# Performance work log

Hardware: AMD Instinct MI355X
Metric: run time of the kernel (lower is better)

The kernel has to match this reference:

```python
"""Hybrid parallel-head-group backbone block for a latent diffusion / flow-matching generator.

Each layer: adaLN modulation -> RMSNorm -> one combined input projection whose columns feed three head groups
(multi-head latent attention with 2-D axial rotary key, 2-D neighbourhood attention with relative position bias,
Fourier token mixing) -> concatenation -> one output projection -> gated residual; then adaLN -> RMSNorm -> gated
MLP with centred depthwise convolution -> gated residual. Context tokens are an un-noised prefix processed by the
same weights (modulated by c_ctx), reading only context tokens; latent tokens read latent + context tokens.

Inputs: x (BATCH, SEQ, D_MODEL), c (BATCH, D_MODEL), ctx (BATCH, CTX_LEN, D_MODEL), c_ctx (D_MODEL,),
per-layer weights stacked on a leading DEPTH axis, g_final (D_MODEL,).
Output: latent stream (BATCH, SEQ, D_MODEL).
"""
import jax, jax.numpy as jnp
from jax import lax
import numpy as np

D_MODEL = 2048
BATCH = 4
SEQ = 4096
DEPTH = 2

GRID_W = 64
CTX_LEN = 256
EPS = 1e-6

MLA_HEADS = 8
MLA_NOPE = 128
MLA_ROPE = 64
MLA_V = 128
MLA_Q_RANK = 512
MLA_KV_RANK = 512
MLA_SCALE = (MLA_NOPE + MLA_ROPE) ** -0.5
ROPE_BASE = 10000.0

NA_HEADS = 4
NA_HEAD_DIM = 128
NA_KH = 8
NA_KW = 16
NA_SCALE = NA_HEAD_DIM ** -0.5

FN_GROUPS = 4
FN_CH = 128

MLA_WIDTH = MLA_HEADS * MLA_V
NA_WIDTH = NA_HEADS * NA_HEAD_DIM
FN_WIDTH = FN_GROUPS * FN_CH
MIX_WIDTH = MLA_WIDTH + NA_WIDTH + FN_WIDTH
IN_SPLITS = (MLA_Q_RANK, MLA_KV_RANK, MLA_ROPE, NA_WIDTH, NA_WIDTH, NA_WIDTH, FN_WIDTH)
IN_COLS = sum(IN_SPLITS)

D_FF = 5632
CONV_W = 3
Q_BLOCK = 128


def rmsnorm(x, g):
    xf = x.astype(jnp.float32)
    y = xf * lax.rsqrt(jnp.mean(xf * xf, axis=-1, keepdims=True) + EPS)
    return (y * g.astype(jnp.float32)).astype(x.dtype)


def split_columns(u):
    offs = np.cumsum(IN_SPLITS)[:-1].tolist()
    return jnp.split(u, offs, axis=-1)


def axial_angles(rows, cols):
    n = MLA_ROPE // 4
    freqs = ROPE_BASE ** (-jnp.arange(n, dtype=jnp.float32) / n)
    ang_r = rows.astype(jnp.float32)[:, None, None] * freqs
    ang_c = cols.astype(jnp.float32)[:, None, None] * freqs
    return ang_r, ang_c


def rotate(x, ang):
    n = x.shape[-1] // 2
    x1, x2 = x[..., :n], x[..., n:]
    cos, sin = jnp.cos(ang).astype(x.dtype), jnp.sin(ang).astype(x.dtype)
    return jnp.concatenate([x1 * cos - x2 * sin, x2 * cos + x1 * sin], axis=-1)


def axial_rope(x, ang_r, ang_c):
    h = x.shape[-1] // 2
    return jnp.concatenate([rotate(x[..., :h], ang_r), rotate(x[..., h:], ang_c)], axis=-1)


def mla_qkv(c_q, c_kv, k_r, g_q, w_uq, g_kv, w_ukv, angles):
    B, L, _ = c_q.shape
    q = (rmsnorm(c_q, g_q) @ w_uq).reshape(B, L, MLA_HEADS, MLA_NOPE + MLA_ROPE)
    kv = (rmsnorm(c_kv, g_kv) @ w_ukv).reshape(B, L, MLA_HEADS, MLA_NOPE + MLA_V)
    q_nope, q_rope = q[..., :MLA_NOPE], q[..., MLA_NOPE:]
    k_nope, v = kv[..., :MLA_NOPE], kv[..., MLA_NOPE:]
    k_rope = k_r[:, :, None, :]
    if angles is not None:
        q_rope = axial_rope(q_rope, *angles)
        k_rope = axial_rope(k_rope, *angles)
    q = jnp.concatenate([q_nope, q_rope], axis=-1)
    k = jnp.concatenate([k_nope, jnp.broadcast_to(k_rope, (B, L, MLA_HEADS, MLA_ROPE))], axis=-1)
    return q, k, v


def blocked_attention(q, k, v, scale):
    B, L, H, dq = q.shape
    dv = v.shape[-1]
    nb = L // Q_BLOCK
    qb = q.reshape(B, nb, Q_BLOCK, H, dq).transpose(1, 0, 2, 3, 4)

    def one_block(qi):
        s = jnp.einsum('bqhd,bkhd->bhqk', qi, k, preferred_element_type=jnp.float32) * scale
        p = jax.nn.softmax(s, axis=-1).astype(v.dtype)
        return jnp.einsum('bhqk,bkhd->bqhd', p, v)

    o = lax.map(one_block, qb)
    return o.transpose(1, 0, 2, 3, 4).reshape(B, L, H * dv)


def neighborhood_attention(q, k, v, k_ctx, v_ctx, rpb):
    B, S, H, d = q.shape
    rows = S // GRID_W
    kh = min(NA_KH, rows)
    qg = q.reshape(B, rows, GRID_W, H, d)
    kg = k.reshape(B, rows, GRID_W, H, d)
    vg = v.reshape(B, rows, GRID_W, H, d)
    w_idx = jnp.arange(GRID_W)
    col_start = jnp.clip(w_idx - NA_KW // 2, 0, GRID_W - NA_KW)
    col_idx = col_start[:, None] + jnp.arange(NA_KW)
    rel_col = col_idx - w_idx[:, None] + (NA_KW - 1)
    nwin = kh * NA_KW

    def one_row(r):
        rs = jnp.clip(r - kh // 2, 0, rows - kh)
        q_r = lax.dynamic_index_in_dim(qg, r, axis=1, keepdims=False)
        k_rows = lax.dynamic_slice_in_dim(kg, rs, kh, axis=1)
        v_rows = lax.dynamic_slice_in_dim(vg, rs, kh, axis=1)
        k_win = k_rows[:, :, col_idx]
        v_win = v_rows[:, :, col_idx]
        rel_row = rs + jnp.arange(kh) - r + (NA_KH - 1)
        bias = rpb[:, rel_row[None, :, None], rel_col[:, None, :]]
        s_win = jnp.einsum('bwhd,bawjhd->bhwaj', q_r, k_win, preferred_element_type=jnp.float32) * NA_SCALE
        s_win = s_win + bias.astype(jnp.float32)
        s_ctx = jnp.einsum('bwhd,bchd->bhwc', q_r, k_ctx, preferred_element_type=jnp.float32) * NA_SCALE
        s = jnp.concatenate([s_win.reshape(B, H, GRID_W, nwin), s_ctx], axis=-1)
        p = jax.nn.softmax(s, axis=-1).astype(v.dtype)
        p_win = p[..., :nwin].reshape(B, H, GRID_W, kh, NA_KW)
        p_ctx = p[..., nwin:]
        return (jnp.einsum('bhwaj,bawjhd->bwhd', p_win, v_win)
                + jnp.einsum('bhwc,bchd->bwhd', p_ctx, v_ctx))

    o = lax.map(one_row, jnp.arange(rows))
    return o.transpose(1, 0, 2, 3, 4).reshape(B, S, H * d)


def fourier_mix(f, w_fnet):
    B, L, _ = f.shape
    fg = f.reshape(B, L, FN_GROUPS, FN_CH).astype(jnp.float32)
    spec = jnp.fft.fft2(fg, axes=(1, 3), norm='ortho').real.astype(f.dtype)
    return jnp.einsum('blgc,gcd->blgd', spec, w_fnet).reshape(B, L, FN_WIDTH)


def conv_ffn(h, w_up, conv_w, conv_b, w_down):
    L = h.shape[1]
    u = h @ w_up
    up = jnp.pad(u, ((0, 0), (CONV_W // 2, CONV_W // 2), (0, 0)))
    u = sum(up[:, j:j + L] * conv_w[j] for j in range(CONV_W)) + conv_b
    gate, val = jnp.split(u, 2, axis=-1)
    return (jax.nn.silu(gate) * val) @ w_down


def heads(t, n_heads):
    B, L, _ = t.shape
    return t.reshape(B, L, n_heads, -1)


def setup_inputs(seed: int = 0) -> dict:
    key = jax.random.key(seed)
    ks = jax.random.split(key, 24)
    D = D_MODEL

    def nrm(k, shape, scale):
        return jax.random.normal(k, shape, jnp.float32) * scale

    return {
        'x': nrm(ks[0], (BATCH, SEQ, D), 1.0),
        'c': nrm(ks[1], (BATCH, D), 1.0),
        'ctx': nrm(ks[2], (BATCH, CTX_LEN, D), 1.0),
        'c_ctx': nrm(ks[3], (D,), 1.0),
        'w_mod': nrm(ks[4], (DEPTH, D, 6 * D), D ** -0.5),
        'b_mod': nrm(ks[5], (DEPTH, 6 * D), 0.02),
        'g_attn': 1.0 + nrm(ks[6], (DEPTH, D), 0.02),
        'g_ffn': 1.0 + nrm(ks[7], (DEPTH, D), 0.02),
        'w_in': nrm(ks[8], (DEPTH, D, IN_COLS), D ** -0.5),
        'g_q': 1.0 + nrm(ks[9], (DEPTH, MLA_Q_RANK), 0.02),
        'w_uq': nrm(ks[10], (DEPTH, MLA_Q_RANK, MLA_HEADS * (MLA_NOPE + MLA_ROPE)), MLA_Q_RANK ** -0.5),
        'g_kv': 1.0 + nrm(ks[11], (DEPTH, MLA_KV_RANK), 0.02),
        'w_ukv': nrm(ks[12], (DEPTH, MLA_KV_RANK, MLA_HEADS * (MLA_NOPE + MLA_V)), MLA_KV_RANK ** -0.5),
        'na_rpb': nrm(ks[13], (DEPTH, NA_HEADS, 2 * NA_KH - 1, 2 * NA_KW - 1), 0.1),
        'w_fnet': nrm(ks[14], (DEPTH, FN_GROUPS, FN_CH, FN_CH), FN_CH ** -0.5),
        'w_out': nrm(ks[15], (DEPTH, MIX_WIDTH, D), MIX_WIDTH ** -0.5),
        'w_up': nrm(ks[16], (DEPTH, D, 2 * D_FF), D ** -0.5),
        'conv_w': nrm(ks[17], (DEPTH, CONV_W, 2 * D_FF), CONV_W ** -0.5),
        'conv_b': nrm(ks[18], (DEPTH, 2 * D_FF), 0.02),
        'w_down': nrm(ks[19], (DEPTH, D_FF, D), D_FF ** -0.5),
        'g_final': 1.0 + nrm(ks[20], (D,), 0.02),
    }


def reference(x, c, ctx, c_ctx, w_mod, b_mod, g_attn, g_ffn, w_in, g_q, w_uq, g_kv, w_ukv,
              na_rpb, w_fnet, w_out, w_up, conv_w, conv_b, w_down, g_final):
    S = x.shape[1]
    pos = jnp.arange(S)
    angles = axial_angles(pos // GRID_W, pos % GRID_W)
    xc = ctx
    mod_in = jax.nn.silu(c)
    modc_in = jax.nn.silu(c_ctx)

    for l in range(DEPTH):
        ctx_out = l < DEPTH - 1
        sh1, sc1, gt1, sh2, sc2, gt2 = jnp.split((mod_in @ w_mod[l] + b_mod[l])[:, None, :], 6, axis=-1)
        csh1, csc1, cgt1, csh2, csc2, cgt2 = jnp.split(modc_in @ w_mod[l] + b_mod[l], 6, axis=-1)

        h = rmsnorm(x, g_attn[l]) * (1 + sc1) + sh1
        hc = rmsnorm(xc, g_attn[l]) * (1 + csc1) + csh1
        cq, ckv, kr, qn, kn, vn, f = split_columns(h @ w_in[l])
        cq_c, ckv_c, kr_c, qn_c, kn_c, vn_c, f_c = split_columns(hc @ w_in[l])

        q_m, k_m, v_m = mla_qkv(cq, ckv, kr, g_q[l], w_uq[l], g_kv[l], w_ukv[l], angles)
        q_mc, k_mc, v_mc = mla_qkv(cq_c, ckv_c, kr_c, g_q[l], w_uq[l], g_kv[l], w_ukv[l], None)
        o_mla = blocked_attention(q_m, jnp.concatenate([k_m, k_mc], axis=1),
                                  jnp.concatenate([v_m, v_mc], axis=1), MLA_SCALE)
        kn_c, vn_c = heads(kn_c, NA_HEADS), heads(vn_c, NA_HEADS)
        o_na = neighborhood_attention(heads(qn, NA_HEADS), heads(kn, NA_HEADS), heads(vn, NA_HEADS),
                                      kn_c, vn_c, na_rpb[l])
        o_fn = fourier_mix(f, w_fnet[l])
        x = x + gt1 * (jnp.concatenate([o_mla, o_na, o_fn], axis=-1) @ w_out[l])

        if ctx_out:
            o_mla_c = blocked_attention(q_mc, k_mc, v_mc, MLA_SCALE)
            o_na_c = blocked_attention(heads(qn_c, NA_HEADS), kn_c, vn_c, NA_SCALE)
            o_fn_c = fourier_mix(f_c, w_fnet[l])
            xc = xc + cgt1 * (jnp.concatenate([o_mla_c, o_na_c, o_fn_c], axis=-1) @ w_out[l])

        h2 = rmsnorm(x, g_ffn[l]) * (1 + sc2) + sh2
        x = x + gt2 * conv_ffn(h2, w_up[l], conv_w[l], conv_b[l], w_down[l])
        if ctx_out:
            h2c = rmsnorm(xc, g_ffn[l]) * (1 + csc2) + csh2
            xc = xc + cgt2 * conv_ffn(h2c, w_up[l], conv_w[l], conv_b[l], w_down[l])

    return rmsnorm(x, g_final)
```

## Files before the change

kernel.hip:

```cpp
#include <hip/hip_runtime.h>
#include <hip/hip_cooperative_groups.h>
#include <cstdio>
namespace cg = cooperative_groups;

#define LAS __attribute__((address_space(3)))
#define GAS __attribute__((address_space(1)))
template <class T> __device__ __forceinline__ T* as_global(T* p) { return p; }
#define DI __device__ __forceinline__
typedef unsigned short bf16_t;
typedef short bf16x8 __attribute__((ext_vector_type(8)));
typedef short s16x4 __attribute__((ext_vector_type(4)));
typedef float f32x4 __attribute__((ext_vector_type(4)));
typedef float f32x2 __attribute__((ext_vector_type(2)));
typedef float f32x16 __attribute__((ext_vector_type(16)));
typedef unsigned u32x4 __attribute__((ext_vector_type(4)));
typedef unsigned u32x2 __attribute__((ext_vector_type(2)));
typedef __bf16 bfv2 __attribute__((ext_vector_type(2)));

constexpr int D = 2048, NB = 4, SEQ = 4096, CTXL = 256, ML = NB * SEQ, MC = NB * CTXL, MT = ML + MC;
constexpr int INC = 3136, UC = 3328;
constexpr int U_CQ = 0, U_CKV = 512, U_QN = 1024, U_KN = 1536, U_VN = 2048, U_F = 2560, U_KR = 3072;
constexpr int DFF = 5632, KEYS = SEQ + CTXL;
constexpr size_t DO_DFT = 0, DO_DFTC = (size_t)4096 * 4096, DO_FF = DO_DFTC + 256 * 512;
static_assert((DO_FF + (size_t)(ML + MC) * 1024) * 2 <= (size_t)ML * 2048 * 4, "d_out scratch");
constexpr float EPS = 1e-6f, LOG2E = 1.4426950408889634f;
constexpr int NT = 512;
constexpr int LDS_BYTES = 136 * 1024;

constexpr size_t al(size_t x) { return (x + 255) & ~(size_t)255; }
constexpr size_t WS_WIN = 0;
constexpr size_t WS_WUQ = WS_WIN + al((size_t)2 * UC * D * 2);
constexpr size_t WS_WUKV = WS_WUQ + al((size_t)2 * 1536 * 512 * 2);
constexpr size_t WS_WOUT = WS_WUKV + al((size_t)2 * 4096 * 512 * 2);
constexpr size_t WS_WUP = WS_WOUT + al((size_t)2 * D * D * 2);
constexpr size_t WS_WDN = WS_WUP + al((size_t)2 * 2 * DFF * D * 2);
constexpr size_t WS_WC = WS_WDN + al((size_t)2 * D * DFF * 2);
constexpr size_t WS_DFTC = WS_WC + al((size_t)2 * 1024 * 1024 * 2);
constexpr size_t WS_TRIG = WS_DFTC + al((size_t)256 * 512 * 2);
constexpr size_t WS_ROPE = WS_TRIG + al(4096 * 8);
constexpr size_t WS_MOD = WS_ROPE + al(64 * 16 * 8);
constexpr size_t WS_CTR = WS_MOD + al((size_t)2 * 5 * 12288 * 4);
constexpr size_t WS_X = WS_CTR + 256;
constexpr size_t WS_H = WS_X + al((size_t)MT * D * 4);
constexpr size_t H_ROWS = 1 + MT + 256;
constexpr size_t WS_CAT = WS_H + al(H_ROWS * D * 2);
constexpr size_t WS_YTC = WS_CAT + al((size_t)MT * D * 2);
constexpr size_t WS_U = WS_YTC + al((size_t)2048 * 512 * 2);
constexpr size_t WS_SSQ = WS_U + al((size_t)MT * UC * 2);
constexpr size_t WS_Q = WS_SSQ + al((size_t)MT * 16 * 4);
constexpr size_t WS_KN = WS_Q + al((size_t)MT * 1536 * 2);
constexpr size_t WS_VT = WS_KN + al((size_t)MT * 1024 * 2);
constexpr size_t WS_VNT = WS_VT + al((size_t)32 * 128 * KEYS * 2);
constexpr size_t WS_YT = WS_VNT + al((size_t)16 * 128 * KEYS * 2);
constexpr size_t WS_END = WS_YT + al((size_t)2048 * 8192 * 2);
constexpr size_t WS_ACT = WS_U;
static_assert(WS_ACT + (size_t)MT * DFF * 2 <= WS_END, "ACT alias");
static_assert((size_t)4096 * 8192 * 2 <= H_ROWS * D * 2, "DFT alias");
static_assert(WS_END <= (size_t)805306368, "workspace");

struct Params { const float* in[21]; float* out; unsigned char* ws; };

DI unsigned pk2(float a, float b) { f32x2 v = {a, b}; bfv2 r = __builtin_convertvector(v, bfv2); return __builtin_bit_cast(unsigned, r); }
DI bf16_t f2bf(float a) { return (bf16_t)(pk2(a, 0.f) & 0xffffu); }
DI float shx(float v, int m, int lane) { return __builtin_bit_cast(float, __builtin_amdgcn_ds_bpermute((lane ^ m) << 2, __builtin_bit_cast(int, v))); }
DI f32x4 bf4(u32x2 w) { f32x4 r; r[0] = __builtin_bit_cast(float, w.x << 16); r[1] = __builtin_bit_cast(float, w.x & 0xffff0000u); r[2] = __builtin_bit_cast(float, w.y << 16); r[3] = __builtin_bit_cast(float, w.y & 0xffff0000u); return r; }
DI float sq4(f32x4 v) { return (v[0] * v[0] + v[1] * v[1]) + (v[2] * v[2] + v[3] * v[3]); }
DI u32x4 pk8(f32x4 a, f32x4 b) { u32x4 w; w.x = pk2(a[0], a[1]); w.y = pk2(a[2], a[3]); w.z = pk2(b[0], b[1]); w.w = pk2(b[2], b[3]); return w; }

namespace pg8 {
constexpr int BM = 256, BK = 64, HALF = 128, HTB = HALF * BK * 2, STAGE_BYTES = 8 * HTB;
DI int lds_byte(int r, int c) { const int st = (r >> 4) * 2 + (c >> 5), rr = r & 15, cc = c & 31, ob = rr * 64 + cc * 2; return st * 1024 + (ob ^ (((ob >> 9) & 1) << 5)); }
DI void stage_rc(int b, int& R, int& C) { const int st = b / 1024, sb = b % 1024, swz = sb ^ (((sb >> 9) & 1) << 5); R = (st >> 1) * 16 + swz / 64; C = (st & 1) * 32 + (swz % 64) / 2; }
DI int perm32(int rho) { const int n = rho >> 4, i = rho & 15; return 8 * (i >> 2) + 4 * n + (i & 3); }
struct Unit { int pm, pn, kob; };
struct Gemm { const bf16_t* A; const bf16_t* Bt; int lda, ldb, K; int conv; };

struct Sched {
    int nM, nN, cnt, G, c, i0, start, kobm = 0;
    DI void init(int nM_, int nN_, int G_, int c_, int start_) { nM = nM_; nN = nN_; cnt = nM * nN; G = G_; c = c_; start = start_;
        i0 = (start_ > c_) ? (start_ - c_ + G_ - 1) / G_ : 0; }
    DI bool next(int i, Unit& u) const {
        const long L = (long)(i0 + i) * G + c - start; if (L >= cnt) return false;
        const int w = (int)L, nig = 8 * nN, gid = w / nig, fm = gid * 8, gsz = (nM - fm) < 8 ? (nM - fm) : 8;
        u.pm = fm + ((w % nig) % gsz); u.pn = (w % nig) / gsz; u.kob = kobm * u.pm; return true;
    }
};
struct OneUnit { Unit u; bool has; DI bool next(int i, Unit& o) const { o = u; return has && i == 0; } };

template <class Epi, class SchedT>
DI void gemm_phase(LAS unsigned char* lds, const Gemm g, const SchedT& S, const Epi& E) {
    int tid = threadIdx.x; asm volatile("" : "+v"(tid));
    const int wid = __builtin_amdgcn_readfirstlane(tid >> 6), lane = tid & 63, wr = wid >> 2, wc = wid & 3, fr = lane & 15, fq = lane >> 4;
    const int K = g.K, nt = K / BK;
    unsigned voffA[2], voffB[2];
    auto mk_voff = [&]() { int t2 = threadIdx.x; asm volatile("" : "+v"(t2));
#pragma unroll
        for (int i = 0; i < 2; ++i) { int R, C; stage_rc(t2 * 16 + i * 8192, R, C); const int Rb = Epi::PERM ? ((R & ~31) + perm32(R & 31)) : R;
            const int Ra = g.conv ? ((R >> 6) * 62 + (R & 63)) : R;
            voffA[i] = (unsigned)(Ra * g.lda + C) * 2u; voffB[i] = (unsigned)(Rb * g.ldb + C) * 2u; } };
    mk_voff();
    const size_t kstep = (size_t)(BK * 2);
    const size_t hstepA = (size_t)(g.conv ? 124 : HALF) * g.lda * 2, hstepB = (size_t)HALF * g.ldb * 2;
    const size_t tstepA = 2 * hstepA, tstepB = 2 * hstepB;
    const unsigned ldsw = (unsigned)wid * 1024u;
    const int aoff = lds_byte(wr * 64 + fr, fq * 8), boff = lds_byte(wc * 32 + fr, fq * 8);
#define PG8_SA(b, h) (((b) * 2 + (h)) * HTB)
#define PG8_SB(b, h) ((4 + (b) * 2 + (h)) * HTB)
#define PG8_STAGE(bufoff, gbase, voff) do { _Pragma("unroll") for (int _i = 0; _i < 2; ++_i) \
        __builtin_amdgcn_global_load_lds((const unsigned*)((const char*)(gbase) + (voff)[_i]), (LAS unsigned*)(lds + (bufoff) + ldsw + _i * 8192), 16, 0, 0); } while (0)
#define PG8_LDA(dst, b, h) do { _Pragma("unroll") for (int m = 0; m < 4; ++m) _Pragma("unroll") for (int k = 0; k < 2; ++k) dst[m][k] = *(const LAS bf16x8*)(lds + PG8_SA(b, h) + aoff + m * 2048 + k * 1024); } while (0)
#define PG8_LDB(dst, b, h) do { _Pragma("unroll") for (int n = 0; n < 2; ++n) _Pragma("unroll") for (int k = 0; k < 2; ++k) dst[n][k] = *(const LAS bf16x8*)(lds + PG8_SB(b, h) + boff + n * 2048 + k * 1024); } while (0)
#define PG8_MMA(ai, bj, At, Bt) do { __builtin_amdgcn_s_setprio(1); _Pragma("unroll") for (int m = 0; m < 4; ++m) _Pragma("unroll") for (int n = 0; n < 2; ++n) _Pragma("unroll") for (int k = 0; k < 2; ++k) \
        acc[ai][bj][m][n] = __builtin_amdgcn_mfma_f32_16x16x32_bf16(Bt[n][k], At[m][k], acc[ai][bj][m][n], 0, 0, 0); __builtin_amdgcn_s_setprio(0); } while (0)
#define PG8_WAIT_V(n) asm volatile("s_waitcnt vmcnt(" #n ")" ::: "memory")
#define PG8_WAIT_L(n) asm volatile("s_waitcnt lgkmcnt(" #n ")" ::: "memory")
#define PG8_BAR __builtin_amdgcn_s_barrier()
#define PG8_SCHED __builtin_amdgcn_sched_barrier(0)
    Unit cur, nxt; int ui = 0;
    if (!S.next(0, cur)) return;
    f32x4 acc[2][2][4][2];
#pragma unroll
    for (int a = 0; a < 2; ++a)
#pragma unroll
        for (int b = 0; b < 2; ++b)
#pragma unroll
// ... 220 lines not shown
                            u32x2 w; w.x = pk2(r[0], r[1]); w.y = pk2(r[2], r[3]); *(u32x2*)(out + o2) = w; }
                    asm volatile("" ::: "memory"); }
        } else {
#pragma unroll
            for (int ai = 0; ai < 2; ++ai)
#pragma unroll
                for (int m = 0; m < 4; ++m) { const size_t off = (size_t)(row0 + wr * 64 + fr + ai * 128 + m * 16) * D + col0;
#pragma unroll
                    for (int bj = 0; bj < 2; ++bj)
#pragma unroll
                        for (int n = 0; n < 2; ++n) { const size_t o2 = off + bj * 128 + n * 16;
                            const f32x4 r = *(const f32x4*)(src + o2) + gv[bj][n] * acc[ai][bj][m][n];
                            u32x2 w; w.x = pk2(r[0], r[1]); w.y = pk2(r[2], r[3]); *(u32x2*)(out + o2) = w; }
                    asm volatile("" ::: "memory"); }
        }
    }
};
DI float dpp_ror1(float v) { return __builtin_bit_cast(float, __builtin_amdgcn_update_dpp(0, __builtin_bit_cast(int, v), 0x121, 0xf, 0xf, false)); }
DI float dpp_ror15(float v) { return __builtin_bit_cast(float, __builtin_amdgcn_update_dpp(0, __builtin_bit_cast(int, v), 0x12f, 0xf, 0xf, false)); }
struct EpiConv {
    static constexpr bool PERM = true;
    bf16_t* ACT; const float* cw; const float* cb; int Mq;
    DI void operator()(AccRef acc, const Unit& u, int wr, int wc, int fr, int fq) const {
#pragma unroll
        for (int n = 0; n < 2; ++n) {
            const int cg_ = 128 * u.pn + 32 * wc + 8 * fq + 4 * n;
#pragma unroll
            for (int ai = 0; ai < 2; ++ai) {
                const int tok0 = 248 * u.pm - 1 + 62 * (2 * ai + wr);
                f32x4 o[4];
#pragma unroll
                for (int bj = 0; bj < 2; ++bj) {
                    f32x4 w[2][4];
#pragma unroll
                    for (int t = 0; t < 3; ++t) w[bj][t] = *(const f32x4*)(cw + (size_t)t * 2 * DFF + bj * DFF + cg_);
                    w[bj][3] = *(const f32x4*)(cb + bj * DFF + cg_);
#pragma unroll
                    for (int m = 0; m < 4; ++m) {
                        const int tok = tok0 + 16 * m + fr; const int msk = tok < ML ? 4095 : 255;
                        const bool hu = (tok & msk) != 0, hd = ((tok + 1) & msk) != 0;
                        f32x4 r = acc[ai][bj][m][n] * w[bj][1] + w[bj][3];
#pragma unroll
                        for (int j = 0; j < 4; ++j) {
                            const float su = (m > 0 && fr == 15) ? acc[ai][bj][(m + 3) & 3][n][j] : acc[ai][bj][m][n][j];
                            const float sd = (m < 3 && fr == 0) ? acc[ai][bj][(m + 1) & 3][n][j] : acc[ai][bj][m][n][j];
                            const float uu = dpp_ror1(su), dd = dpp_ror15(sd);
                            r[j] += hu ? uu * w[bj][0][j] : 0.f; r[j] += hd ? dd * w[bj][2][j] : 0.f; }
                        if (bj == 0) {
#pragma unroll
                            for (int j = 0; j < 4; ++j) o[m][j] = r[j] * __builtin_amdgcn_rcpf(1.f + __builtin_amdgcn_exp2f(-LOG2E * r[j]));
                        } else o[m] = o[m] * r;
                    }
                }
#pragma unroll
                for (int m = 0; m < 4; ++m) { const int li = 16 * m + fr, tok = tok0 + li;
                    if (li >= 1 && li <= 62 && tok < Mq) { u32x2 v; v.x = pk2(o[m][0], o[m][1]); v.y = pk2(o[m][2], o[m][3]);
                        *(u32x2*)(ACT + (size_t)tok * DFF + cg_) = v; } }
            }
        }
    }
};

struct Frame {
    LAS unsigned char* lds; unsigned char* ldsg; int tid, lane, wave, G, vcu;
    const Params& P; unsigned char* ws;
    DI const float* inp(int i) const { return as_global(P.in[i]); }
    DI float* outp() const { return as_global(P.out); }
    DI int nrep(int d) const { int n = 1 + d; asm volatile("" : "+s"(n)); return n; }
    DI void refresh() { int t = threadIdx.x; asm volatile("" : "+v"(t)); tid = t; lane = t & 63; wave = __builtin_amdgcn_readfirstlane(t >> 6);
        long z = 0; asm volatile("" : "+s"(z)); ws = P.ws + z;
        int g = gridDim.x, bx = blockIdx.x; asm volatile("" : "+s"(g), "+s"(bx)); G = g; vcu = (g % 8 == 0) ? (bx % 8) * (g / 8) + bx / 8 : bx; }
};

DI void p_mod(const Frame& F) {
    LAS float* sv = (LAS float*)F.lds; LAS float* red = sv + 5 * 2048;
    const float* c = F.inp(1); const float* cc = F.inp(3);
    for (int i = F.tid; i < 5 * 2048; i += NT) { const int r = i >> 11, k = i & 2047; const float v = r < 4 ? c[r * 2048 + k] : cc[k]; sv[i] = v / (1.f + __expf(-v)); }
    __syncthreads();
    float* mod = (float*)(F.ws + WS_MOD);
    for (int tile = F.vcu; tile < 768; tile += F.G) {
        const int l = tile / 384, colb = (tile % 384) * 32, cl = F.tid & 31, kg = F.tid >> 5;
        const float* w = F.inp(4) + (size_t)l * 2048 * 12288 + colb + cl;
        float a0 = 0.f, a1 = 0.f, a2 = 0.f, a3 = 0.f, a4 = 0.f;
#pragma unroll 16
        for (int k = kg * 128; k < kg * 128 + 128; ++k) { const float wv = __builtin_nontemporal_load(w + (size_t)k * 12288); a0 += sv[k] * wv; a1 += sv[2048 + k] * wv; a2 += sv[4096 + k] * wv; a3 += sv[6144 + k] * wv; a4 += sv[8192 + k] * wv; }
        LAS float* rp = red + (kg * 32 + cl) * 5; rp[0] = a0; rp[1] = a1; rp[2] = a2; rp[3] = a3; rp[4] = a4;
        __syncthreads();
        if (F.tid < 160) { const int r = F.tid >> 5; float s = 0.f;
#pragma unroll
            for (int q = 0; q < 16; ++q) s += red[(q * 32 + cl) * 5 + r];
            mod[(size_t)(l * 5 + r) * 12288 + colb + cl] = s + F.inp(5)[l * 12288 + colb + cl]; }
        __syncthreads();
    }
}
DI void p_tables(const Frame& F) {
    const int gt = F.vcu * NT + F.tid, gn = F.G * NT;
    LAS f32x2* t4096 = (LAS f32x2*)F.lds;
    __syncthreads();
    for (int i = F.tid; i < 4096; i += NT) { f32x2 v; v.x = cospif((float)i / 2048.f); v.y = sinpif((float)i / 2048.f); t4096[i] = v; }
    __syncthreads();
    f32x2* rope = (f32x2*)(F.ws + WS_ROPE);
    for (int i = gt; i < 1024; i += gn) { const int pos = i >> 4, k = i & 15; const float fr = powf(10000.f, -(float)k / 16.f); const float a = (float)pos * fr; f32x2 v; v.x = cosf(a); v.y = sinf(a); rope[i] = v; }
    if (gt < 32) ((unsigned*)(F.ws + WS_CTR))[gt] = 0u;
    if (F.tid == 0) *(float**)(F.ws + WS_CTR + 128) = F.outp();
    bf16_t* dc = (bf16_t*)F.outp() + DO_DFTC;
    for (int i = gt; i < 256 * 512; i += gn) { const int lp = i >> 9, cc = i & 511, part = cc >> 8, l = cc & 255; const f32x2 t = t4096[((lp * l) & 255) * 16];
        dc[i] = f2bf((part ? -t.y : t.x) * (1.f / 16.f)); }
    bf16_t* wc = (bf16_t*)(F.ws + WS_WC); const float* wf = F.inp(14);
    for (int i = gt; i < 2 * 4 * 2 * 128 * 128; i += gn) {
        const int d = i & 127, cch = (i >> 7) & 127, part = (i >> 14) & 1, g = (i >> 15) & 3, l = i >> 17;
        const float* wp = wf + ((size_t)(l * 4 + g) * 128) * 128 + d; float sacc = 0.f;
        for (int c2 = 0; c2 < 128; ++c2) { const f32x2 t = t4096[((cch * c2) & 127) * 32]; sacc += (part ? t.y : t.x) * wp[(size_t)c2 * 128]; }
        sacc *= 0.08838834764831845f;
        bf16_t* row = wc + ((size_t)l * 1024 + (g * 2 + part) * 128 + d) * 256;
        row[cch] = f2bf(sacc); row[128 + cch] = f2bf(part ? -sacc : sacc);
    }
    bf16_t* dft = (bf16_t*)F.outp() + DO_DFT;
    for (int ch = gt; ch < 4096 * 512; ch += gn) { const int lp = ch >> 9, k0 = (ch & 511) * 8; f32x4 a, b;
#pragma unroll
        for (int j = 0; j < 8; ++j) { const int k = k0 + j; const f32x2 t = t4096[(lp * (k & 2047) + (k == 2048 ? lp * 2048 : 0)) & 4095];
            const float v = (k <= 2048 ? t.x : -t.y) * ((k == 0 || k == 2048) ? (1.f / 128.f) : (1.f / 64.f));
            if (j < 4) a[j] = v; else b[j - 4] = v; }
        *(u32x4*)(dft + (size_t)lp * 4096 + k0) = pk8(a, b); }
    __syncthreads();
}
struct CvDesc { const float* src; const float* kscale; bf16_t* dst; int K, Nsrc, Ndst, mapid, ntiles; };
DI int cv_map(int mapid, int n) {
    if (mapid == 1) return n < 1024 ? n : (n < 3072 ? n + 64 : (n < 3136 ? n - 2048 : -1));
    if (mapid == 2) { const int which = n >> 10, h = (n >> 7) & 7, j = n & 127; return h * 256 + which * 128 + j; }
    if (mapid == 3) { const int pn = n >> 8, bj = (n >> 7) & 1, q = n & 127; return bj * DFF + pn * 128 + q; }
    return n;
}
DI CvDesc cv_desc(const Frame& F, int m) {
    const int l = m / 6, j = m % 6; CvDesc d; d.kscale = nullptr; d.mapid = 0;
    if (j == 0) { d.src = F.inp(8) + (size_t)l * D * INC; d.K = D; d.Nsrc = INC; d.dst = (bf16_t*)(F.ws + WS_WIN) + (size_t)l * UC * D; d.Ndst = UC; d.mapid = 1; }
    else if (j == 1) { d.src = F.inp(10) + (size_t)l * 512 * 1536; d.K = 512; d.Nsrc = 1536; d.dst = (bf16_t*)(F.ws + WS_WUQ) + (size_t)l * 1536 * 512; d.Ndst = 1536; d.kscale = F.inp(9) + l * 512; }
    else if (j == 2) { d.src = F.inp(12) + (size_t)l * 512 * 2048; d.K = 512; d.Nsrc = 2048; d.dst = (bf16_t*)(F.ws + WS_WUKV) + (size_t)l * 2048 * 512; d.Ndst = 2048; d.kscale = F.inp(11) + l * 512; d.mapid = 2; }
    else if (j == 3) { d.src = F.inp(15) + (size_t)l * D * D; d.K = D; d.Nsrc = D; d.dst = (bf16_t*)(F.ws + WS_WOUT) + (size_t)l * D * D; d.Ndst = D; }
    else if (j == 4) { d.src = F.inp(16) + (size_t)l * D * 2 * DFF; d.K = D; d.Nsrc = 2 * DFF; d.dst = (bf16_t*)(F.ws + WS_WUP) + (size_t)l * 2 * DFF * D; d.Ndst = 2 * DFF; d.mapid = 3; }
    else { d.src = F.inp(19) + (size_t)l * DFF * D; d.K = DFF; d.Nsrc = D; d.dst = (bf16_t*)(F.ws + WS_WDN) + (size_t)l * D * DFF; d.Ndst = D; }
    d.ntiles = (d.Ndst / 128) * (d.K / 64); return d;
}
struct CvTile { const float* src; const float* kscale; bf16_t* dst; int K, Nsrc, sc0, sc1, n0, k0; bool ok; };
DI CvTile cv_tile(const Frame& F, int t) {
    CvTile r; r.ok = false;
    for (int m = 0; m < 12; ++m) { const CvDesc d = cv_desc(F, m);
        if (t < d.ntiles) { const int ntn = d.Ndst / 128; r.n0 = (t % ntn) * 128; r.k0 = (t / ntn) * 64; r.src = d.src; r.kscale = d.kscale; r.dst = d.dst; r.K = d.K; r.Nsrc = d.Nsrc;
            r.sc0 = cv_map(d.mapid, r.n0); r.sc1 = cv_map(d.mapid, r.n0 + 64); r.ok = true; return r; }
        t -= d.ntiles; }
    return r;
}
DI void cv_load(const Frame& F, const CvTile& t, f32x4 (&r)[4]) {
#pragma unroll
    for (int h = 0; h < 2; ++h) { const int sc = h ? t.sc1 : t.sc0;
#pragma unroll
        for (int p = 0; p < 2; ++p) { const int kk = p * 32 + (F.tid >> 4);
            f32x4 v = {0.f, 0.f, 0.f, 0.f};
            if (sc >= 0) { v = __builtin_nontemporal_load((const f32x4*)(t.src + (size_t)(t.k0 + kk) * t.Nsrc + sc + (F.tid & 15) * 4)); if (t.kscale) v *= t.kscale[t.k0 + kk]; }
            r[h * 2 + p] = v; } }
}
DI void p_convert(const Frame& F) {
    LAS float* ts = (LAS float*)F.lds;
    int t = F.vcu; CvTile cur = cv_tile(F, t); f32x4 r[4]; int buf = 0;
    if (cur.ok) cv_load(F, cur, r);
    while (cur.ok) {
        LAS float* tb = ts + buf * (2 * 64 * 65);
#pragma unroll
        for (int h = 0; h < 2; ++h)
#pragma unroll
            for (int p = 0; p < 2; ++p) { const int kk = p * 32 + (F.tid >> 4); LAS float* q = tb + h * (64 * 65) + kk * 65 + (F.tid & 15) * 4;
                q[0] = r[h * 2 + p][0]; q[1] = r[h * 2 + p][1]; q[2] = r[h * 2 + p][2]; q[3] = r[h * 2 + p][3]; }
        __syncthreads();
        const CvTile nxt = cv_tile(F, t + F.G);
        if (nxt.ok) cv_load(F, nxt, r);
#pragma unroll
        for (int h = 0; h < 2; ++h) { const int n = F.tid >> 3, kc = F.tid & 7; const LAS float* q = tb + h * (64 * 65) + n; f32x4 a, b;
#pragma unroll
            for (int j = 0; j < 4; ++j) { a[j] = q[(kc * 8 + j) * 65]; b[j] = q[(kc * 8 + 4 + j) * 65]; }
            *(u32x4*)(cur.dst + (size_t)(cur.n0 + h * 64 + n) * cur.K + cur.k0 + kc * 8) = pk8(a, b); }
        buf ^= 1; t += F.G; cur = nxt;
    }
    __syncthreads();
}

DI void norm_phase(const Frame& F, const float* xl, const float* xc, const bf16_t* xb, int M, const float* g, const float* modl, int sh_off, int sc_off, bf16_t* H, float* outf) {
    const int gw = F.vcu * 8 + F.wave, nw = F.G * 8;
    for (int row = gw; row < M; row += nw) {
        f32x4 v[8]; float ss = 0.f;
        if (xb) {
#pragma unroll
            for (int i = 0; i < 4; ++i) { const u32x4 w = *(const u32x4*)(xb + (size_t)row * D + i * 512 + F.lane * 8); v[2 * i] = bf4((u32x2){w.x, w.y}); v[2 * i + 1] = bf4((u32x2){w.z, w.w}); ss += sq4(v[2 * i]) + sq4(v[2 * i + 1]); }
        } else { const float* xr = row < ML ? xl + (size_t)row * D : xc + (size_t)(row - ML) * D;
#pragma unroll
            for (int i = 0; i < 4; ++i) { v[2 * i] = *(const f32x4*)(xr + i * 512 + F.lane * 8); v[2 * i + 1] = *(const f32x4*)(xr + i * 512 + F.lane * 8 + 4); ss += sq4(v[2 * i]) + sq4(v[2 * i + 1]); } }
#pragma unroll
        for (int o = 32; o >= 1; o >>= 1) ss += shx(ss, o, F.lane);
        const float rs = __builtin_amdgcn_rsqf(ss * (1.f / 2048.f) + EPS);
        const int midx = row < ML ? (row >> 12) : 4;
#pragma unroll
        for (int i = 0; i < 4; ++i) { const int col = i * 512 + F.lane * 8;
            const f32x4 g0 = *(const f32x4*)(g + col), g1 = *(const f32x4*)(g + col + 4);
            if (outf) { *(f32x4*)(outf + (size_t)row * D + col) = v[2 * i] * rs * g0; *(f32x4*)(outf + (size_t)row * D + col + 4) = v[2 * i + 1] * rs * g1; }
            else { const float* mp = modl + (size_t)midx * 12288 + col;
                const f32x4 s0 = *(const f32x4*)(mp + sc_off), s1 = *(const f32x4*)(mp + sc_off + 4), h0 = *(const f32x4*)(mp + sh_off), h1 = *(const f32x4*)(mp + sh_off + 4);
                *(u32x4*)(H + (size_t)row * D + col) = pk8(v[2 * i] * rs * g0 * (1.f + s0) + h0, v[2 * i + 1] * rs * g1 * (1.f + s1) + h1); } }
    }
}

struct AttnItem {
    const bf16_t* q; const bf16_t* kn; const bf16_t* kr; const bf16_t* vt; bf16_t* o;
    int ldq, ldk, ldo, lat_row0, ctx_row0, t0, ntl, nctx, mode, r0, hn;
};
template <int DQ>
DI void attn_item(const Frame& F, const AttnItem& it, const LAS float* rpb_lds) {
    constexpr int KP = DQ + 8, VP = 72, KS = DQ / 16;
    constexpr int KBYTES = 64 * KP * 2, VBYTES = 128 * VP * 2;
    LAS unsigned char* base = F.lds;
    int tid = threadIdx.x; asm volatile("" : "+v"(tid));
    const int lane = tid & 63, w = __builtin_amdgcn_readfirstlane(tid >> 6), qq = lane & 31, hh = lane >> 5;
    const bool grpB = w >= 4;
    const int ntile = it.ntl + it.nctx;
    u32x4 rk[2], rr, rv[2];
    auto gload = [&](int ti) {
        int rowb, vcol;
        if (ti < it.ntl) { const int kt = it.t0 + ti; rowb = it.lat_row0 + kt * 64; vcol = kt * 64; } else { const int j = ti - it.ntl; rowb = it.ctx_row0 + j * 64; vcol = SEQ + j * 64; }
#pragma unroll
        for (int i = 0; i < 2; ++i) { const int id = tid + i * NT; rk[i] = *(const u32x4*)(it.kn + (size_t)(rowb + (id >> 4)) * it.ldk + (id & 15) * 8);
            rv[i] = *(const u32x4*)(it.vt + (size_t)(id >> 3) * KEYS + vcol + (id & 7) * 8); }
        if (DQ == 192) rr = *(const u32x4*)(it.kr + (size_t)(rowb + (tid >> 3)) * UC + (tid & 7) * 8);
    };
    auto lstore = [&](int ti) {
        LAS unsigned char* kb = base + (ti & 1) * KBYTES; LAS unsigned char* vb = base + 2 * KBYTES + (ti % 3) * VBYTES;
#pragma unroll
        for (int i = 0; i < 2; ++i) { const int id = tid + i * NT; *(LAS u32x4*)(kb + ((id >> 4) * KP + (id & 15) * 8) * 2) = rk[i];
            *(LAS u32x4*)(vb + ((id >> 3) * VP + (id & 7) * 8) * 2) = rv[i]; }
        if (DQ == 192) *(LAS u32x4*)(kb + ((tid >> 3) * KP + 128 + (tid & 7) * 8) * 2) = rr;
    };
    bf16x8 qf[KS];
    { const bf16_t* qp = it.q + (size_t)(32 * w + qq) * it.ldq + 8 * hh;
#pragma unroll
        for (int ks = 0; ks < KS; ++ks) qf[ks] = *(const bf16x8*)(qp + 16 * ks); }
    f32x16 o[4];
#pragma unroll
    for (int db = 0; db < 4; ++db)
#pragma unroll
        for (int i = 0; i < 16; ++i) o[db][i] = 0.f;
    f32x16 s[2];
    float mrun = -INFINITY, lrun = 0.f;
    const int r = it.r0 + (w >> 1), wq = 32 * (w & 1) + qq;
    const int rs = min(max(r - 4, 0), 56), cs = min(max(wq - 8, 0), 48);
    auto active = [&](int ti) { const int krow = it.t0 + ti; return !(it.mode == 1 && ti < it.ntl && (krow < rs || krow > rs + 7)); };
    auto qk = [&](int ti) {
        if (!active(ti)) return;
        const int krow_l = (qq & 3) + 4 * ((qq >> 3) & 1) + 8 * ((qq >> 2) & 1) + 16 * (qq >> 4);
        LAS unsigned char* kb = base + (ti & 1) * KBYTES + (krow_l * KP + 8 * hh) * 2;
#pragma unroll
        for (int blk = 0; blk < 2; ++blk)
#pragma unroll
            for (int i = 0; i < 16; ++i) s[blk][i] = 0.f;
        bf16x8 kf[3][2];
#pragma unroll
        for (int p = 0; p < 2; ++p)
#pragma unroll
// ... 49 lines not shown
#pragma unroll
        for (int st = 0; st < 4; ++st) {
            if (st + 1 < 4) {
#pragma unroll
                for (int db = 0; db < 4; ++db) vf[(st + 1) & 1][db] = vload(st + 1, db); }
            __builtin_amdgcn_sched_barrier(0);
            const int blk = st >> 1, s2 = st & 1;
            u32x4 pw; pw.x = pk2(s[blk][8 * s2], s[blk][8 * s2 + 1]); pw.y = pk2(s[blk][8 * s2 + 2], s[blk][8 * s2 + 3]);
            pw.z = pk2(s[blk][8 * s2 + 4], s[blk][8 * s2 + 5]); pw.w = pk2(s[blk][8 * s2 + 6], s[blk][8 * s2 + 7]);
            const bf16x8 pf = __builtin_bit_cast(bf16x8, pw);
#pragma unroll
            for (int db = 0; db < 4; ++db) o[db] = __builtin_amdgcn_mfma_f32_32x32x16_bf16(vf[st & 1][db], pf, o[db], 0, 0, 0);
            __builtin_amdgcn_sched_barrier(0);
        }
    };

    __syncthreads();
    gload(0); lstore(0);
    if (ntile > 1) gload(1);
    __syncthreads();
    for (int ti = 0; ti < ntile; ++ti) {
        qk(ti);
        if (grpB) { if (ti + 1 < ntile) lstore(ti + 1); if (ti + 2 < ntile) gload(ti + 2); __syncthreads(); }
        smpv(ti);
        if (!grpB) { if (ti + 1 < ntile) lstore(ti + 1); if (ti + 2 < ntile) gload(ti + 2); __syncthreads(); }
    }
    const float lt = lrun + shx(lrun, 32, lane), inv = 1.f / lt;
    bf16_t* op = it.o + (size_t)(32 * w + qq) * it.ldo + 4 * hh;
#pragma unroll
    for (int db = 0; db < 4; ++db)
#pragma unroll
        for (int ig = 0; ig < 4; ++ig) { u32x2 v; v.x = pk2(o[db][4 * ig] * inv, o[db][4 * ig + 1] * inv); v.y = pk2(o[db][4 * ig + 2] * inv, o[db][4 * ig + 3] * inv);
            *(u32x2*)(op + 32 * db + 8 * ig) = v; }
}

#ifndef MLAREP
#define MLAREP 1
#endif
DI void mixer_attention(const Frame& F, int layer, int cidx) {
    const int nitems = (layer == 0 ? 816 : 768) + 512 * (MLAREP - 1);
    bf16_t* U = (bf16_t*)(F.ws + WS_U); bf16_t* Q = (bf16_t*)(F.ws + WS_Q); bf16_t* KN = (bf16_t*)(F.ws + WS_KN);
    bf16_t* VT = (bf16_t*)(F.ws + WS_VT); bf16_t* VNT = (bf16_t*)(F.ws + WS_VNT); bf16_t* CAT = (bf16_t*)(F.ws + WS_CAT);
    unsigned* ctr = (unsigned*)(F.ws + WS_CTR) + cidx;
    LAS float* rpb = (LAS float*)(F.lds + 112 * 1024);
    volatile LAS int* slot = (volatile LAS int*)(F.lds + 112 * 1024 + 8192);
    __syncthreads();
    for (int i = F.tid; i < 4 * 465; i += NT) rpb[i] = F.inp(13)[layer * 4 * 465 + i] * LOG2E;
    for (int step = 0;; ++step) {
        int idx;
        if (step < 2) idx = F.vcu + 256 * step;
        else {
            __syncthreads();
            if (F.tid == 0) *slot = (int)atomicAdd(ctr, 1u);
            __syncthreads();
            idx = 512 + *slot;
        }
        if (idx >= nitems) break;
        AttnItem it; it.kr = nullptr; it.mode = 0; it.r0 = 0; it.hn = 0; it.nctx = 4;
        if (idx < 512 || (idx >= 768 && idx < 800)) {
            int b, h, row0;
            if (idx < 512) { b = idx >> 7; h = (idx >> 4) & 7; row0 = b * 4096 + (idx & 15) * 256; it.t0 = 0; it.ntl = 64; }
            else { const int j = idx - 768; b = j >> 3; h = j & 7; row0 = ML + b * 256; it.t0 = 0; it.ntl = 0; }
            it.q = Q + (size_t)row0 * 1536 + h * 192; it.ldq = 1536;
            it.kn = KN + h * 128; it.ldk = 1024; it.kr = U + U_KR;
            it.vt = VT + (size_t)(b * 8 + h) * 128 * KEYS;
            it.o = CAT + (size_t)row0 * D + h * 128; it.ldo = D;
            it.lat_row0 = b * 4096; it.ctx_row0 = ML + b * 256;
            attn_item<192>(F, it, rpb);
        } else {
            int b, hn, row0;
            if (idx < 768) { const int j = idx - 512; b = j >> 6; hn = (j >> 4) & 3; const int R = j & 15; row0 = b * 4096 + R * 256;
                const int rlo = max(4 * R - 4, 0), rhi = min(max(4 * R - 1, 0), 56) + 7; it.t0 = rlo; it.ntl = rhi - rlo + 1; it.mode = 1; it.r0 = 4 * R; it.hn = hn; }
            else { const int j = idx - 800; b = j >> 2; hn = j & 3; row0 = ML + b * 256; it.t0 = 0; it.ntl = 0; }
            it.q = U + (size_t)row0 * UC + U_QN + hn * 128; it.ldq = UC;
            it.kn = U + U_KN + hn * 128; it.ldk = UC;
            it.vt = VNT + (size_t)(b * 4 + hn) * 128 * KEYS;
            it.o = CAT + (size_t)row0 * D + 1024 + hn * 128; it.ldo = D;
            it.lat_row0 = b * 4096; it.ctx_row0 = ML + b * 256;
            attn_item<128>(F, it, rpb);
        }
    }
}

#ifndef PHMASK
#define PHMASK 0x7ff
#endif
#define PH(k) (((PHMASK) >> (k)) & 1)
#ifndef DUPMASK
#define DUPMASK 0x000
#endif
#define REP(k) for (int rep_ = 0, nrep_ = F.nrep((DUPMASK >> (k)) & 1); rep_ < nrep_; ++rep_)
#define Hbuf ((bf16_t*)(F.ws + WS_H))
#define H (Hbuf + D)
#define X ((bf16_t*)(F.ws + WS_X))
#define U ((bf16_t*)(F.ws + WS_U))
#define SSQ ((float*)(F.ws + WS_SSQ))
#define CAT ((bf16_t*)(F.ws + WS_CAT))
#define mod ((const float*)(F.ws + WS_MOD))
#define rope ((const f32x2*)(F.ws + WS_ROPE))
#define GSYNC() do { grid.sync(); F.refresh(); } while (0)
DI void layer_body(Frame& F, cg::grid_group& grid, const int l) {
        const int Mq = l == 0 ? MT : ML;
#define modl (mod + (size_t)l * 5 * 12288)
#define xbl (l == 0 ? (const bf16_t*)nullptr : (const bf16_t*)X)
        REP(1) {
        if (PH(1)) norm_phase(F, F.inp(0), F.inp(2), xbl, MT, F.inp(6) + l * D, modl, 0, 2048, H, nullptr);
        GSYNC(); }
        REP(2) {
        { pg8::Gemm g{H, (const bf16_t*)(F.ws + WS_WIN) + (size_t)l * UC * D, D, D, D, 0};
          pg8::Sched S; S.init(MT / 256, UC / 256, F.G, F.vcu, 0);
          EpiU E{U, SSQ, (bf16_t*)(F.ws + WS_VNT), rope, 0.08838834764831845f * LOG2E, (bf16_t*)F.outp() + DO_FF};
          if (PH(2)) pg8::gemm_phase(F.lds, g, S, E); }
        GSYNC(); }
        REP(3) {
        { int start = 0;
          { pg8::Gemm g{U + U_CQ, (const bf16_t*)(F.ws + WS_WUQ) + (size_t)l * 1536 * 512, UC, 512, 512, 0};
            pg8::Sched S; S.init(Mq / 256, 6, F.G, F.vcu, start); start += (Mq / 256) * 6;
            EpiQ E{(bf16_t*)(F.ws + WS_Q), SSQ, rope, 0.07216878364870323f * LOG2E};
            if (PH(3)) pg8::gemm_phase(F.lds, g, S, E); }
          { pg8::Gemm g{U + U_CKV, (const bf16_t*)(F.ws + WS_WUKV) + (size_t)l * 2048 * 512, UC, 512, 512, 0};
            pg8::Sched S; S.init(MT / 256, 8, F.G, F.vcu, start); start += (MT / 256) * 8;
            EpiKV E{(bf16_t*)(F.ws + WS_KN), (bf16_t*)(F.ws + WS_VT), SSQ};
            if (PH(4)) pg8::gemm_phase(F.lds, g, S, E); }
          { pg8::Gemm g{(const bf16_t*)(F.ws + WS_WC) + (size_t)l * 1024 * 256, (const bf16_t*)F.outp() + DO_FF, 256, 1024, 256, 0};
            SchedY S; S.init(F.G, F.vcu, start); start += 144;
            EpiY E{(bf16_t*)(F.ws + WS_YT), (bf16_t*)(F.ws + WS_YTC), 0};
            if (PH(5)) pg8::gemm_phase(F.lds, g, S, E); }
          if (l == 0) { pg8::Gemm g{(const bf16_t*)(F.ws + WS_WC) + (size_t)l * 1024 * 256, (const bf16_t*)F.outp() + DO_FF + (size_t)ML * 1024, 256, 1024, 256, 0};
            pg8::Sched S; S.init(4, MC / 256, F.G, F.vcu, start); S.kobm = 256;
            EpiY E{(bf16_t*)(F.ws + WS_YT), (bf16_t*)(F.ws + WS_YTC), ML};
            if (PH(5)) pg8::gemm_phase(F.lds, g, S, E); } }
        GSYNC(); }
        REP(7) {
        if (F.vcu < 128 || (l == 0 && F.vcu < 136)) {
            const bool cx = F.vcu >= 128; const int ld = cx ? 512 : 4096;
            long zo = 0; asm volatile("" : "+s"(zo)); const bf16_t* dftp = (const bf16_t*)F.P.out + zo;
            pg8::Gemm g{dftp + (cx ? DO_DFTC : DO_DFT), (const bf16_t*)(F.ws + (cx ? WS_YTC : WS_YT)), ld, ld, ld, 0};
            pg8::OneUnit S; S.u.pm = cx ? 0 : (F.vcu & 15); S.u.pn = cx ? (F.vcu - 128) : (F.vcu >> 4); S.u.kob = 0; S.has = true;
            EpiF E{CAT, cx ? 1 : 0}; if (PH(6)) pg8::gemm_phase(F.lds, g, S, E); }
        if (PH(7)) mixer_attention(F, l, l + 2 * rep_);
        GSYNC(); }
        REP(8) {
        { pg8::Gemm g{CAT, (const bf16_t*)(F.ws + WS_WOUT) + (size_t)l * D * D, D, D, D, 0};
          pg8::Sched S; S.init(Mq / 256, 8, F.G, F.vcu, 0);
          EpiRes E{F.inp(0), F.inp(2), xbl, X, modl + 4096};
          if (PH(8)) pg8::gemm_phase(F.lds, g, S, E); }
        GSYNC(); }
        REP(4) {
        if (PH(1)) norm_phase(F, nullptr, nullptr, X, Mq, F.inp(7) + l * D, modl, 6144, 8192, H, nullptr);
        GSYNC(); }
        REP(10) {
        { pg8::Gemm g{Hbuf, (const bf16_t*)(F.ws + WS_WUP) + (size_t)l * 2 * DFF * D, D, D, D, 1};
          pg8::Sched S; S.init((Mq + 247) / 248, 44, F.G, F.vcu, 0);
          EpiConv E{(bf16_t*)(F.ws + WS_ACT), F.inp(17) + (size_t)l * 3 * 2 * DFF, F.inp(18) + (size_t)l * 2 * DFF, Mq};
          if (PH(10)) pg8::gemm_phase(F.lds, g, S, E); }
        GSYNC(); }
        { pg8::Gemm g{(const bf16_t*)(F.ws + WS_ACT), (const bf16_t*)(F.ws + WS_WDN) + (size_t)l * D * DFF, DFF, DFF, DFF, 0};
          pg8::Sched S; S.init(Mq / 256, 8, F.G, F.vcu, 0);
          EpiRes E{nullptr, nullptr, X, X, modl + 10240};
          if (PH(9)) pg8::gemm_phase(F.lds, g, S, E); }
        GSYNC();

}

__global__ void __launch_bounds__(NT) fwd_megakernel(Params p) {
    extern __shared__ __attribute__((aligned(16))) unsigned char lds_raw[];
    cg::grid_group grid = cg::this_grid();
    const int tid_ = threadIdx.x, G_ = gridDim.x, bx_ = blockIdx.x;
    Frame F{(LAS unsigned char*)lds_raw, lds_raw, tid_, tid_ & 63, __builtin_amdgcn_readfirstlane(tid_ >> 6), G_, (G_ % 8 == 0) ? (bx_ % 8) * (G_ / 8) + bx_ / 8 : bx_, p, p.ws};
    REP(0) { if (PH(0)) { p_mod(F);
    p_tables(F);
    p_convert(F); }
    GSYNC(); }

    for (int l = 0; l < 2; ++l) layer_body(F, grid, l);
    if (PH(1)) norm_phase(F, nullptr, nullptr, X, ML, F.inp(20), nullptr, 0, 0, nullptr, F.outp());
}
#undef Hbuf
#undef H
#undef X
#undef U
#undef SSQ
#undef CAT
#undef mod
#undef rope
#undef modl
#undef xbl


extern "C" void kernel_launch(void* const* d_in, const int* in_sizes, int n_in, void* d_out, int out_size, void* d_ws, size_t ws_size, hipStream_t stream) {
    static int grid_blocks = 0;
    if (!grid_blocks) {
        int dev = 0, cus = 0, per_cu = 0;
        hipGetDevice(&dev);
        hipDeviceGetAttribute(&cus, hipDeviceAttributeMultiprocessorCount, dev);
        hipFuncSetAttribute((const void*)fwd_megakernel, hipFuncAttributeMaxDynamicSharedMemorySize, LDS_BYTES);
        hipOccupancyMaxActiveBlocksPerMultiprocessor(&per_cu, (const void*)fwd_megakernel, NT, LDS_BYTES);
        if (per_cu < 1) { fprintf(stderr, "occupancy query says %d blocks/CU\n", per_cu); per_cu = 1; }
        grid_blocks = cus;
        if (ws_size < WS_END) fprintf(stderr, "workspace too small: %zu < %zu\n", ws_size, (size_t)WS_END);
    }
    Params p{};
    for (int i = 0; i < 21; ++i) p.in[i] = (const float*)d_in[i];
    p.out = (float*)d_out; p.ws = (unsigned char*)d_ws;
    void* args[] = {&p};
    hipError_t e = hipLaunchCooperativeKernel((const void*)fwd_megakernel, dim3(grid_blocks), dim3(NT), args, LDS_BYTES, stream);
    if (e != hipSuccess) fprintf(stderr, "cooperative launch failed: %s (grid %d)\n", hipGetErrorString(e), grid_blocks);
}
```

Baseline: 5.710 ms.

## Replace cooperative grid sync with hierarchical per-XCD atomic barrier

Swaps cg grid.sync inside the layer body for a custom two-level barrier. Blocks first count in at their own XCD, then one block per XCD arrives at a top-level counter, which cuts cross-die atomic traffic on each grid-wide sync. It also deepens p_convert's load prefetch to two tiles ahead and raises the unroll in the modulation GEMV. The risks are a memset before every launch, spin timeouts that break out silently, and memory-ordering subtleties in the hand-written barrier.

Result: faster. 5.457 ms (-4.4%).

```diff
diff --git a/kernel.hip b/kernel.hip
--- a/kernel.hip
+++ b/kernel.hip
@@ -40,7 +40,8 @@
 constexpr size_t WS_ROPE = WS_TRIG + al(4096 * 8);
 constexpr size_t WS_MOD = WS_ROPE + al(64 * 16 * 8);
 constexpr size_t WS_CTR = WS_MOD + al((size_t)2 * 5 * 12288 * 4);
-constexpr size_t WS_X = WS_CTR + 256;
+constexpr size_t WS_BAR = WS_CTR + 256;
+constexpr size_t WS_X = WS_BAR + 16384;
 constexpr size_t WS_H = WS_X + al((size_t)MT * D * 4);
 constexpr size_t H_ROWS = 1 + MT + 256;
 constexpr size_t WS_CAT = WS_H + al(H_ROWS * D * 2);
@@ -427,7 +428,7 @@
         const int l = tile / 384, colb = (tile % 384) * 32, cl = F.tid & 31, kg = F.tid >> 5;
         const float* w = F.inp(4) + (size_t)l * 2048 * 12288 + colb + cl;
         float a0 = 0.f, a1 = 0.f, a2 = 0.f, a3 = 0.f, a4 = 0.f;
-#pragma unroll 16
+#pragma unroll 32
         for (int k = kg * 128; k < kg * 128 + 128; ++k) { const float wv = __builtin_nontemporal_load(w + (size_t)k * 12288); a0 += sv[k] * wv; a1 += sv[2048 + k] * wv; a2 += sv[4096 + k] * wv; a3 += sv[6144 + k] * wv; a4 += sv[8192 + k] * wv; }
         LAS float* rp = red + (kg * 32 + cl) * 5; rp[0] = a0; rp[1] = a1; rp[2] = a2; rp[3] = a3; rp[4] = a4;
         __syncthreads();
@@ -506,24 +507,27 @@
 }
 DI void p_convert(const Frame& F) {
     LAS float* ts = (LAS float*)F.lds;
-    int t = F.vcu; CvTile cur = cv_tile(F, t); f32x4 r[4]; int buf = 0;
-    if (cur.ok) cv_load(F, cur, r);
+    int t = F.vcu; CvTile cur = cv_tile(F, t), nx1 = cv_tile(F, t + F.G); f32x4 r0[4], r1[4]; int buf = 0;
+    if (cur.ok) cv_load(F, cur, r0);
+    if (nx1.ok) cv_load(F, nx1, r1);
     while (cur.ok) {
         LAS float* tb = ts + buf * (2 * 64 * 65);
 #pragma unroll
         for (int h = 0; h < 2; ++h)
 #pragma unroll
             for (int p = 0; p < 2; ++p) { const int kk = p * 32 + (F.tid >> 4); LAS float* q = tb + h * (64 * 65) + kk * 65 + (F.tid & 15) * 4;
-                q[0] = r[h * 2 + p][0]; q[1] = r[h * 2 + p][1]; q[2] = r[h * 2 + p][2]; q[3] = r[h * 2 + p][3]; }
+                q[0] = r0[h * 2 + p][0]; q[1] = r0[h * 2 + p][1]; q[2] = r0[h * 2 + p][2]; q[3] = r0[h * 2 + p][3]; }
         __syncthreads();
-        const CvTile nxt = cv_tile(F, t + F.G);
-        if (nxt.ok) cv_load(F, nxt, r);
+#pragma unroll
+        for (int i = 0; i < 4; ++i) r0[i] = r1[i];
+        const CvTile nx2 = cv_tile(F, t + 2 * F.G);
+        if (nx2.ok) cv_load(F, nx2, r1);
 #pragma unroll
         for (int h = 0; h < 2; ++h) { const int n = F.tid >> 3, kc = F.tid & 7; const LAS float* q = tb + h * (64 * 65) + n; f32x4 a, b;
 #pragma unroll
             for (int j = 0; j < 4; ++j) { a[j] = q[(kc * 8 + j) * 65]; b[j] = q[(kc * 8 + 4 + j) * 65]; }
             *(u32x4*)(cur.dst + (size_t)(cur.n0 + h * 64 + n) * cur.K + cur.k0 + kc * 8) = pk8(a, b); }
-        buf ^= 1; t += F.G; cur = nxt;
+        buf ^= 1; t += F.G; cur = nx1; nx1 = nx2;
     }
     __syncthreads();
 }
@@ -739,6 +743,68 @@
     }
 }
 
+
+#define XB_TMO      128
+#define XB_XCNT(j)  (256  + 64 * (j))
+#define XB_XSUB(j)  (1280 + 64 * (j))
+#define XB_XGEN(j)  (2304 + 64 * (j))
+#define XB_TOP      3328
+#define XB_TOPGEN   3392
+#define XCD_BAR_WORDS 3456
+#define XB_SPIN_CAP (1u << 18)
+__device__ __forceinline__ unsigned xb_ld(unsigned* p)              { return __hip_atomic_load(p, __ATOMIC_RELAXED, __HIP_MEMORY_SCOPE_AGENT); }
+__device__ __forceinline__ unsigned xb_add(unsigned* p, unsigned v) { return __hip_atomic_fetch_add(p, v, __ATOMIC_RELAXED, __HIP_MEMORY_SCOPE_AGENT); }
+__device__ __forceinline__ unsigned xb_xcc_id() { return (unsigned)__builtin_amdgcn_s_getreg((3 << 11) | 20) & 0xFu; }
+#define XB_SPIN(cond, bar) do { unsigned _sp = 0; while (cond) { __builtin_amdgcn_s_sleep(1); \
+    if ((++_sp & 255u) == 0u) { if (xb_ld(&(bar)[XB_TMO])) break; if (_sp > XB_SPIN_CAP) { atomicAdd(&(bar)[XB_TMO], 1u); break; } } } } while (0)
+struct XcdBarrier { unsigned* bar; unsigned x; volatile LAS unsigned* st; };
+__device__ __forceinline__ XcdBarrier xcd_barrier_post(unsigned* bar, volatile LAS unsigned* st) {
+    XcdBarrier b; b.bar = bar; b.x = xb_xcc_id(); b.st = st;
+    if (threadIdx.x == 0) (void)xb_add(&bar[XB_XCNT(b.x)], 1u);
+    return b;
+}
+__device__ __forceinline__ void xcd_barrier_complete(unsigned* bar, unsigned x, unsigned& nloc, unsigned& nx) {
+    const unsigned G = gridDim.x * gridDim.y * gridDim.z;
+    unsigned sum, cnt, mine, sp = 0u;
+    for (;;) {
+        sum = 0u; cnt = 0u; mine = 0u;
+#pragma unroll
+        for (unsigned j = 0; j < 16; ++j) { const unsigned c = xb_ld(&bar[XB_XCNT(j)]); sum += c; cnt += (c > 0u) ? 1u : 0u; mine = (j == x) ? c : mine; }
+        if (sum == G) break;
+        __builtin_amdgcn_s_sleep(1);
+        if ((++sp & 255u) == 0u) { if (xb_ld(&bar[XB_TMO])) break; if (sp > XB_SPIN_CAP) { atomicAdd(&bar[XB_TMO], 1u); break; } }
+    }
+    nloc = mine > 0u ? mine : 1u; nx = cnt > 0u ? cnt : 1u;
+}
+__device__ __forceinline__ void xcd_barrier(const XcdBarrier& b) {
+    asm volatile("s_waitcnt vmcnt(0)" ::: "memory");
+    __syncthreads();
+    if (threadIdx.x == 0) {
+        unsigned* bar = b.bar;
+        __builtin_amdgcn_s_waitcnt(0);
+        unsigned nloc = b.st[0], nx = b.st[1];
+        if (nloc == 0u) { xcd_barrier_complete(bar, b.x, nloc, nx); b.st[0] = nloc; b.st[1] = nx; }
+        const unsigned old = xb_add(&bar[XB_XSUB(b.x)], 1u);
+        const unsigned gen = old / nloc;
+        if (old + 1u == (gen + 1u) * nloc) {
+            __builtin_amdgcn_fence(__ATOMIC_RELEASE, "agent");
+            asm volatile("s_waitcnt vmcnt(0)" ::: "memory");
+            const unsigned og = xb_add(&bar[XB_TOP], 1u);
+            const unsigned tg = og / nx;
+            if (og + 1u == (tg + 1u) * nx) xb_add(&bar[XB_TOPGEN], 1u);
+            else XB_SPIN(xb_ld(&bar[XB_TOPGEN]) == tg, bar);
+            __builtin_amdgcn_fence(__ATOMIC_ACQUIRE, "agent");
+            xb_add(&bar[XB_XGEN(b.x)], 1u);
+            asm volatile("s_waitcnt vmcnt(0)" ::: "memory");
+        } else {
+            XB_SPIN(xb_ld(&bar[XB_XGEN(b.x)]) == gen, bar);
+            __builtin_amdgcn_fence(__ATOMIC_ACQUIRE, "agent");
+            asm volatile("s_waitcnt vmcnt(0)" ::: "memory");
+        }
+    }
+    __syncthreads();
+}
+
 #ifndef PHMASK
 #define PHMASK 0x7ff
 #endif
@@ -755,8 +821,8 @@
 #define CAT ((bf16_t*)(F.ws + WS_CAT))
 #define mod ((const float*)(F.ws + WS_MOD))
 #define rope ((const f32x2*)(F.ws + WS_ROPE))
-#define GSYNC() do { grid.sync(); F.refresh(); } while (0)
-DI void layer_body(Frame& F, cg::grid_group& grid, const int l) {
+#define GSYNC() do { F.refresh(); { XcdBarrier xb_{(unsigned*)(F.ws + WS_BAR), xb_xcc_id(), (volatile LAS unsigned*)(F.lds + 135 * 1024)}; xcd_barrier(xb_); } F.refresh(); } while (0)
+DI void layer_body(Frame& F, const int l) {
         const int Mq = l == 0 ? MT : ML;
 #define modl (mod + (size_t)l * 5 * 12288)
 #define xbl (l == 0 ? (const bf16_t*)nullptr : (const bf16_t*)X)
@@ -825,12 +891,16 @@
     cg::grid_group grid = cg::this_grid();
     const int tid_ = threadIdx.x, G_ = gridDim.x, bx_ = blockIdx.x;
     Frame F{(LAS unsigned char*)lds_raw, lds_raw, tid_, tid_ & 63, __builtin_amdgcn_readfirstlane(tid_ >> 6), G_, (G_ % 8 == 0) ? (bx_ % 8) * (G_ / 8) + bx_ / 8 : bx_, p, p.ws};
+    volatile LAS unsigned* xst = (volatile LAS unsigned*)(F.lds + 135 * 1024);
+    if (F.tid == 0) { xst[0] = 0u; xst[1] = 0u; }
+    __syncthreads();
+    (void)xcd_barrier_post((unsigned*)(p.ws + WS_BAR), xst);
     REP(0) { if (PH(0)) { p_mod(F);
     p_tables(F);
     p_convert(F); }
-    GSYNC(); }
-
-    for (int l = 0; l < 2; ++l) layer_body(F, grid, l);
+    grid.sync(); F.refresh(); }
+
+    for (int l = 0; l < 2; ++l) layer_body(F, l);
     if (PH(1)) norm_phase(F, nullptr, nullptr, X, ML, F.inp(20), nullptr, 0, 0, nullptr, F.outp());
 }
 #undef Hbuf
@@ -860,6 +930,7 @@
     Params p{};
     for (int i = 0; i < 21; ++i) p.in[i] = (const float*)d_in[i];
     p.out = (float*)d_out; p.ws = (unsigned char*)d_ws;
+    hipMemsetAsync((unsigned char*)d_ws + WS_BAR, 0, 16384, stream);
     void* args[] = {&p};
     hipError_t e = hipLaunchCooperativeKernel((const void*)fwd_megakernel, dim3(grid_blocks), dim3(NT), args, LDS_BYTES, stream);
     if (e != hipSuccess) fprintf(stderr, "cooperative launch failed: %s (grid %d)\n", hipGetErrorString(e), grid_blocks);
```
